# Kernel tuning notes

Measured on AMD Instinct MI355X. Metric: run time of the kernel, lower is better.

## Reference

```python
import math
import jax, jax.numpy as jnp
from jax import lax

D_MODEL = 1024
BATCH = 16
SEQ = 256
DEPTH = 2
DEC_BATCH = 8
DEC_SEQ = 4096
PAST_LEN = 256

GRID_W = 64
EPS = 1e-6
GATE_FLOOR = 1e-30
GDN_HEADS = 4
GDN_DK = 64
GDN_DV = 64
GDN_CONV = 5
GDN_CHUNK = 64
GDN_QK = GDN_HEADS * GDN_DK
GDN_W = GDN_HEADS * GDN_DV
GDN_CONV_CH = 2 * GDN_QK + GDN_W
HG_HEADS = 4
HG_DK = 64
HG_DV = 64
HG_CHUNK = 64
HG_QK = HG_HEADS * HG_DK
HG_W = HG_HEADS * HG_DV
MLA_HEADS = 4
MLA_Q_RANK = 384
MLA_KV_RANK = 256
MLA_NOPE = 128
MLA_ROPE = 64
MLA_DV = 128
MLA_QK = MLA_NOPE + MLA_ROPE
MLA_W = MLA_HEADS * MLA_DV
ROPE_BASE = 10000.0
Q_BLOCK = 128
MIX_W = GDN_W + HG_W + MLA_W
IN_SIZES = (GDN_QK, GDN_QK, GDN_W, GDN_W, 2 * GDN_HEADS, 2 * GDN_HEADS,
            HG_QK, HG_W, 2 * HG_QK, HG_W,
            MLA_Q_RANK, MLA_KV_RANK, MLA_ROPE)
IN_DIM = sum(IN_SIZES)
D_FF = -(-8 * D_MODEL // (3 * 256)) * 256


F32 = jnp.float32


def _split(x, sizes):
    out, off = [], 0
    for s in sizes:
        out.append(x[..., off:off + s])
        off += s
    return out


def rmsnorm(x, w):
    xf = x.astype(F32)
    y = xf * lax.rsqrt(jnp.mean(xf * xf, axis=-1, keepdims=True) + EPS)
    return (y * w.astype(F32)).astype(x.dtype)


def l2norm(x):
    return x * lax.rsqrt(jnp.sum(x * x, axis=-1, keepdims=True) + EPS)


def centred_dwconv(x, w):
    k = w.shape[-1]
    return lax.conv_general_dilated(
        x, w.T[:, None, :].astype(x.dtype), window_strides=(1,),
        padding=[(k // 2, k // 2)], dimension_numbers=('NWC', 'WIO', 'NWC'),
        feature_group_count=x.shape[-1])


def axial_rope(n):
    rows = n // GRID_W
    row = jnp.repeat(jnp.arange(rows, dtype=F32), GRID_W)
    col = jnp.tile(jnp.arange(GRID_W, dtype=F32), rows)
    nf = MLA_ROPE // 4
    inv = ROPE_BASE ** (-jnp.arange(nf, dtype=F32) / nf)
    ang = jnp.stack([row[:, None] * inv, col[:, None] * inv], axis=1)
    return jnp.cos(ang), jnp.sin(ang)


def apply_rope(x, cos, sin):
    xs = x.astype(F32).reshape(x.shape[:-1] + (2, 2, MLA_ROPE // 4))
    x1, x2 = xs[..., 0, :], xs[..., 1, :]
    out = jnp.stack([x1 * cos - x2 * sin, x2 * cos + x1 * sin], axis=-2)
    return out.reshape(x.shape).astype(x.dtype)


def _heads_first(t, n_chunks, chunk):
    b, _, h = t.shape[:3]
    t = t.reshape((b, n_chunks, chunk, h) + t.shape[3:])
    return t.transpose((0, 3, 1, 2) + tuple(range(4, t.ndim)))


def gdn_scan(q, k, v, g, beta, s0):
    bsz, t_len, h, dk = q.shape
    dv = v.shape[-1]
    c = GDN_CHUNK
    n = t_len // c
    qb = _heads_first(q * dk ** -0.5, n, c)
    kb = _heads_first(k, n, c)
    vb = _heads_first(v, n, c)
    gc = jnp.cumsum(_heads_first(g, n, c), axis=-1)
    bt = _heads_first(beta, n, c)[..., None]
    idx = jnp.arange(c)
    incl = idx[:, None] >= idx[None, :]
    strict = idx[:, None] > idx[None, :]
    diff = gc[..., :, None] - gc[..., None, :]
    decay = jnp.where(incl, jnp.exp(jnp.where(incl, diff, 0.0)), 0.0)
    k_beta = kb * bt
    m = jnp.where(strict, jnp.einsum('bhnik,bhnjk->bhnij', k_beta, kb) * decay, 0.0)
    a_mat = m + jnp.eye(c, dtype=m.dtype)
    rhs = jnp.concatenate([vb * bt, k_beta * jnp.exp(gc)[..., None]], axis=-1)
    sol = lax.linalg.triangular_solve(a_mat, rhs, left_side=True, lower=True, unit_diagonal=True)
    u, w = sol[..., :dv], sol[..., dv:]
    att = jnp.where(incl, jnp.einsum('bhnik,bhnjk->bhnij', qb, kb) * decay, 0.0)
    q_dec = qb * jnp.exp(gc)[..., None]
    k_tail = kb * jnp.exp(gc[..., -1:] - gc)[..., None]
    g_last = jnp.exp(gc[..., -1])

    def step(s, xs):
        att_i, u_i, w_i, qd_i, kt_i, gl_i = xs
        v_new = u_i - jnp.einsum('bhck,bhkv->bhcv', w_i, s)
        o = jnp.einsum('bhck,bhkv->bhcv', qd_i, s) + jnp.einsum('bhij,bhjv->bhiv', att_i, v_new)
        s = s * gl_i[..., None, None] + jnp.einsum('bhck,bhcv->bhkv', kt_i, v_new)
        return s, o

    xs = tuple(jnp.moveaxis(a, 2, 0) for a in (att, u, w, q_dec, k_tail, g_last))
    s_fin, o = lax.scan(step, s0.astype(F32), xs)
    return o.transpose(1, 0, 3, 2, 4).reshape(bsz, t_len, h, dv), s_fin


def hgrn_scan(q, k, v, logf, s0):
    bsz, t_len, h, _ = q.shape
    dv = v.shape[-1]
    c = HG_CHUNK
    n = t_len // c
    idx = jnp.arange(c)
    causal = (idx[:, None] >= idx[None, :])[:, :, None]

    def step(s, xs):
        qc, kc, vc, lf = xs
        bc = jnp.cumsum(lf, axis=2)
        diff = bc[:, :, :, None, :] - bc[:, :, None, :, :]
        dec = jnp.where(causal, jnp.exp(jnp.where(causal, diff, 0.0)), 0.0)
        att = jnp.einsum('bhtk,bhtsk,bhsk->bhts', qc, dec, kc)
        o = jnp.einsum('bhts,bhsv->bhtv', att, vc) + jnp.einsum('bhtk,bhkv->bhtv', qc * jnp.exp(bc), s)
        bl = bc[:, :, -1, :]
        s = s * jnp.exp(bl)[..., None] + jnp.einsum('bhsk,bhsv->bhkv', kc * jnp.exp(bl[:, :, None, :] - bc), vc)
        return s, o

    xs = tuple(jnp.moveaxis(_heads_first(a, n, c), 2, 0) for a in (q, k, v, logf))
    s_fin, o = lax.scan(step, s0.astype(F32), xs)
    return o.transpose(1, 0, 3, 2, 4).reshape(bsz, t_len, h, dv), s_fin


def _flip(t):
    return jnp.flip(t, axis=1)


def gdn_mixer(q, k, v, z, a, b, conv_w, a_log, dt_bias, norm_w, s_fwd, s_bwd):
    bsz, t_len, _ = q.shape
    qkv = jax.nn.silu(centred_dwconv(jnp.concatenate([q, k, v], axis=-1), conv_w)).astype(F32)
    q, k, v = _split(qkv, (GDN_QK, GDN_QK, GDN_W))
    q = l2norm(q.reshape(bsz, t_len, GDN_HEADS, GDN_DK))
    k = l2norm(k.reshape(bsz, t_len, GDN_HEADS, GDN_DK))
    v = v.reshape(bsz, t_len, GDN_HEADS, GDN_DV)
    a = a.astype(F32).reshape(bsz, t_len, 2, GDN_HEADS)
    b = b.astype(F32).reshape(bsz, t_len, 2, GDN_HEADS)
    g = -jnp.exp(a_log.astype(F32)) * jax.nn.softplus(a + dt_bias.astype(F32))
    beta = jax.nn.sigmoid(b)
    o_f, sf = gdn_scan(q, k, v, g[:, :, 0], beta[:, :, 0], s_fwd)
    o_b, sb = gdn_scan(_flip(q), _flip(k), _flip(v), _flip(g[:, :, 1]), _flip(beta[:, :, 1]), s_bwd)
    o = o_f + _flip(o_b)
    o = rmsnorm(o, norm_w) * jax.nn.silu(z.astype(F32).reshape(bsz, t_len, GDN_HEADS, GDN_DV))
    return o.reshape(bsz, t_len, GDN_W), sf, sb


def hgrn_mixer(q, i, f, g, lb, norm_w, s_fwd, s_bwd):
    bsz, t_len, _ = q.shape
    q = q.astype(F32).reshape(bsz, t_len, HG_HEADS, HG_DK)
    v = i.astype(F32).reshape(bsz, t_len, HG_HEADS, HG_DV)
    f = f.astype(F32).reshape(bsz, t_len, 2, HG_HEADS, HG_DK)
    lb = lb.astype(F32).reshape(HG_HEADS, HG_DK)
    gate = lb + (1.0 - lb) * jax.nn.sigmoid(f)
    logf = jnp.log(jnp.maximum(gate, GATE_FLOOR))
    k = (1.0 - lb) * jax.nn.sigmoid(-f)
    o_f, sf = hgrn_scan(q, k[:, :, 0], v, logf[:, :, 0], s_fwd)
    o_b, sb = hgrn_scan(_flip(q), _flip(k[:, :, 1]), _flip(v), _flip(logf[:, :, 1]), s_bwd)
    o = o_f + _flip(o_b)
    o = rmsnorm(o, norm_w) * jax.nn.sigmoid(g.astype(F32).reshape(bsz, t_len, HG_HEADS, HG_DV))
    return o.reshape(bsz, t_len, HG_W), sf, sb


def mla_keys(c_kv, k_rope, w_ukv):
    bsz, s_len, _ = c_kv.shape
    kv = (c_kv @ w_ukv).reshape(bsz, s_len, MLA_HEADS, MLA_NOPE + MLA_DV)
    k = jnp.concatenate([kv[..., :MLA_NOPE],
                         jnp.broadcast_to(k_rope[:, :, None, :], (bsz, s_len, MLA_HEADS, MLA_ROPE))], axis=-1)
    return k, kv[..., MLA_NOPE:]


def blocked_attention(q, k, v):
    bsz, t_len, h, dq = q.shape
    nb = t_len // Q_BLOCK
    scale = dq ** -0.5
    qb = q.reshape(bsz, nb, Q_BLOCK, h, dq).transpose(1, 0, 2, 3, 4)

    def one_block(qi):
        s = jnp.einsum('bqhd,bshd->bhqs', qi, k, preferred_element_type=F32) * scale
        p = jax.nn.softmax(s, axis=-1)
        return jnp.einsum('bhqs,bshd->bqhd', p.astype(v.dtype), v)

    o = lax.map(one_block, qb)
    return o.transpose(1, 0, 2, 3, 4).reshape(bsz, t_len, h, v.shape[-1])


def trunk_layer(x, cond, p, gdn_s0, hgrn_s0, rope, ctx_ckv, ctx_kr):
    bsz, t_len, _ = x.shape
    mod = (jax.nn.silu(cond) @ p['w_ada'] + p['b_ada'])[:, None, :]
    sh1, sc1, gt1, sh2, sc2, gt2 = jnp.split(mod, 6, axis=-1)
    h = rmsnorm(x, p['g_pre_mix']) * (1.0 + sc1) + sh1
    (gq, gk, gv, gz, ga, gb, hq, hi, hf, hg, mcq, mckv, mkr) = _split(h @ p['w_in'], IN_SIZES)
    o_gdn, gsf, gsb = gdn_mixer(gq, gk, gv, gz, ga, gb, p['gdn_conv_w'], p['gdn_a_log'],
                                p['gdn_dt_bias'], p['gdn_norm_w'], gdn_s0[:, 0], gdn_s0[:, 1])
    o_hg, hsf, hsb = hgrn_mixer(hq, hi, hf, hg, p['hgrn_lb'], p['hgrn_norm_w'],
                                hgrn_s0[:, 0], hgrn_s0[:, 1])
    q = (rmsnorm(mcq, p['mla_q_norm_w']) @ p['mla_w_uq']).reshape(bsz, t_len, MLA_HEADS, MLA_QK)
    c_kv = rmsnorm(mckv, p['mla_kv_norm_w'])
    if rope is None:
        k, v = mla_keys(c_kv, mkr, p['mla_w_ukv'])
    else:
        cos, sin = rope
        q = jnp.concatenate([q[..., :MLA_NOPE],
                             apply_rope(q[..., MLA_NOPE:], cos[:, None], sin[:, None])], axis=-1)
        k_lat, v_lat = mla_keys(c_kv, apply_rope(mkr, cos, sin), p['mla_w_ukv'])
        k_ctx, v_ctx = mla_keys(ctx_ckv, ctx_kr, p['mla_w_ukv'])
        k = jnp.concatenate([k_lat, k_ctx], axis=1)
        v = jnp.concatenate([v_lat, v_ctx], axis=1)
    o_mla = blocked_attention(q, k, v).reshape(bsz, t_len, MLA_W)
# ... rest of the reference not shown
```

## Files before the change

### kernel.hip

```cpp
#include <hip/hip_runtime.h>
#include <hip/hip_cooperative_groups.h>
#include <cstdio>
namespace cg = cooperative_groups;

typedef unsigned short u16;
using bf16x8 = __attribute__((ext_vector_type(8))) short;
using f32x4  = __attribute__((ext_vector_type(4))) float;

#define T_CTX 4096
#define T_ALL 36864
#define PW 3072
#define DFF 2816
#define LDS_BYTES 73728
#define NTHR 256

#define P_GQKV 0
#define P_GZ 768
#define P_HQ 1024
#define P_HI 1280
#define P_HF 1536
#define P_HG 2048
#define P_MCQ 2304
#define P_MCKV 2688
#define P_MKR 2944
// ... 180 lines not shown
    u16* hp = dst + (size_t)t * 1024;
#pragma unroll
    for (int i = 0; i < 4; ++i) {
      float4 gp = *(const float4*)(gpre + i * 256 + lane * 4);
      float4 s1 = *(const float4*)(sh + i * 256 + lane * 4);
      float4 c1 = *(const float4*)(sc + i * 256 + lane * 4);
      float h0 = x[i * 4 + 0] * rstd * gp.x * (1.f + c1.x) + s1.x;
      float h1 = x[i * 4 + 1] * rstd * gp.y * (1.f + c1.y) + s1.y;
      float h2 = x[i * 4 + 2] * rstd * gp.z * (1.f + c1.z) + s1.z;
      float h3 = x[i * 4 + 3] * rstd * gp.w * (1.f + c1.w) + s1.w;
      uint2 o;
      o.x = (unsigned)f2bf(h0) | ((unsigned)f2bf(h1) << 16);
      o.y = (unsigned)f2bf(h2) | ((unsigned)f2bf(h3) << 16);
      *(uint2*)(hp + i * 256 + lane * 4) = o;
    }
  }
}

__device__ __forceinline__ void unpack8(const uint4 v, float (&f)[8]);
__device__ __forceinline__ uint4 pack8(const float (&f)[8]);
__device__ __forceinline__ void rowpass_b0(const Params& p, int l) {
  const int tidl = tid_l();
  const int lane = tidl & 63, w = tidl >> 6;
  for (int t = blockIdx.x * 4 + w; t < T_ALL + 2048; t += gridDim.x * 4) {
    if (t >= T_ALL) {
      const int r = t - T_ALL, b = r >> 8, s = r & 255;
      if (lane < 32) {
        const float* ck = p.cache_ckv + (((size_t)b * 2 + l) * 256 + s) * 256 + lane * 8;
        const float4 x0 = *(const float4*)ck, x1 = *(const float4*)(ck + 4);
        const float f[8] = {x0.x, x0.y, x0.z, x0.w, x1.x, x1.y, x1.z, x1.w};
        *(uint4*)(p.CKVC + (size_t)r * 256 + lane * 8) = pack8(f);
      } else if (lane < 40) {
        const float* kr = p.cache_kr + (((size_t)b * 2 + l) * 256 + s) * 64 + (lane - 32) * 8;
        const float4 x0 = *(const float4*)kr, x1 = *(const float4*)(kr + 4);
        const float f[8] = {x0.x, x0.y, x0.z, x0.w, x1.x, x1.y, x1.z, x1.w};
        *(uint4*)(p.KRC + (size_t)r * 64 + (lane - 32) * 8) = pack8(f);
      }
      continue;
    }
    u16* pr = p.P + (size_t)t * PW;
    {
      float f[8]; float ss = 0.f;
      if (lane < 48) {
        unpack8(*(const uint4*)(pr + P_MCQ + lane * 8), f);
#pragma unroll
        for (int i = 0; i < 8; ++i) ss += f[i] * f[i];
      }
      ss = wave_sum(ss);
      const float rstd = rsqrtf(ss * (1.f / 384.f) + 1e-6f);
      if (lane < 48) {
        const float* wq = p.mla_q_norm_w + l * 384 + lane * 8;
        const float4 w0 = *(const float4*)wq, w1 = *(const float4*)(wq + 4);
        f[0] *= rstd * w0.x; f[1] *= rstd * w0.y; f[2] *= rstd * w0.z; f[3] *= rstd * w0.w;
        f[4] *= rstd * w1.x; f[5] *= rstd * w1.y; f[6] *= rstd * w1.z; f[7] *= rstd * w1.w;
        *(uint4*)(pr + P_MCQ + lane * 8) = pack8(f);
      }
    }
    {
      float f[8]; float ss = 0.f;
      if (lane < 32) {
        unpack8(*(const uint4*)(pr + P_MCKV + lane * 8), f);
#pragma unroll
        for (int i = 0; i < 8; ++i) ss += f[i] * f[i];
      }
      ss = wave_sum(ss);
      const float rstd = rsqrtf(ss * (1.f / 256.f) + 1e-6f);
      if (lane < 32) {
        const float* wk = p.mla_kv_norm_w + l * 256 + lane * 8;
        const float4 w0 = *(const float4*)wk, w1 = *(const float4*)(wk + 4);
        f[0] *= rstd * w0.x; f[1] *= rstd * w0.y; f[2] *= rstd * w0.z; f[3] *= rstd * w0.w;
        f[4] *= rstd * w1.x; f[5] *= rstd * w1.y; f[6] *= rstd * w1.z; f[7] *= rstd * w1.w;
        *(uint4*)(pr + P_MCKV + lane * 8) = pack8(f);
        if (t < T_CTX) {
          const int b = t >> 8, s = t & 255;
          float* op = p.out + OUT_CKV + (((size_t)b * 2 + l) * 256 + s) * 256 + lane * 8;
          *(float4*)op = make_float4(f[0], f[1], f[2], f[3]);
          *(float4*)(op + 4) = make_float4(f[4], f[5], f[6], f[7]);
        }
      }
    }
    {
      float v = bf2f(pr[P_MKR + lane]);
      if (t < T_CTX) {
        int b = t >> 8, s = t & 255;
        p.out[OUT_KR + (((size_t)b * 2 + l) * 256 + s) * 64 + lane] = v;
      } else {
        int pos = (t - T_CTX) & 4095;
        int axis = lane >> 5, half = (lane >> 4) & 1, f = lane & 15;
        float posf = axis == 0 ? (float)(pos >> 6) : (float)(pos & 63);
        float inv = exp2f(-(float)f * (13.287712379549449f / 16.f));
        float ang = posf * inv;
        float sn, cs;
        __sincosf(ang, &sn, &cs);
        float other = __shfl_xor(v, 16);
        float o = half == 0 ? v * cs - other * sn : v * cs + other * sn;
        pr[P_MKR + lane] = f2bf(o);
      }
    }
  }
}

#define P_QH 2304
#define P_KH 2560
__device__ __forceinline__ void rowpass_b2(const Params& p, int l) {
  const int tidl = tid_l();
  const int lane = tidl & 63, w = tidl >> 6;
  float cw[8][5], cv[8][5];
#pragma unroll
  for (int e = 0; e < 8; ++e)
#pragma unroll
    for (int j = 0; j < 5; ++j) {
      cw[e][j] = p.gdn_conv_w[((size_t)l * 768 + 8 * lane + e) * 5 + j];
      cv[e][j] = p.gdn_conv_w[((size_t)l * 768 + 512 + 8 * (lane & 31) + e) * 5 + j];
    }
  u16* VH = p.HQ + (size_t)T_ALL * 768;
  for (int t = blockIdx.x * 4 + w; t < T_ALL; t += gridDim.x * 4) {
    const int len = t < T_CTX ? 256 : 4096;
    const int tau = t < T_CTX ? (t & 255) : ((t - T_CTX) & 4095);
    float y[8], yv[8];
#pragma unroll
    for (int e = 0; e < 8; ++e) { y[e] = 0.f; yv[e] = 0.f; }
#pragma unroll
    for (int j = 0; j < 5; ++j) {
      const int tt = tau + j - 2;
      if (tt >= 0 && tt < len) {
        const u16* pr = p.P + (size_t)(t + j - 2) * PW;
        float f[8];
        unpack8(*(const uint4*)(pr + 8 * lane), f);
#pragma unroll
        for (int e = 0; e < 8; ++e) y[e] += cw[e][j] * f[e];
        if (lane < 32) {
          unpack8(*(const uint4*)(pr + 512 + 8 * lane), f);
#pragma unroll
          for (int e = 0; e < 8; ++e) yv[e] += cv[e][j] * f[e];
        }
      }
    }
    float ss = 0.f;
#pragma unroll
    for (int e = 0; e < 8; ++e) { y[e] = siluf_(y[e]); yv[e] = siluf_(yv[e]); ss += y[e] * y[e]; }
    ss += __shfl_xor(ss, 1); ss += __shfl_xor(ss, 2); ss += __shfl_xor(ss, 4);
    const float rn = rsqrtf(ss + 1e-6f) * (lane < 32 ? 0.125f : 1.f);
#pragma unroll
    for (int e = 0; e < 8; ++e) y[e] *= rn;
    *(uint4*)(p.P + (size_t)t * PW + P_QH + 8 * lane) = pack8(y);
    if (lane < 32) *(uint4*)(VH + (size_t)t * 256 + 8 * lane) = pack8(yv);
  }
}

__device__ __forceinline__ void unpack8(const uint4 v, float (&f)[8]) {
  f[0] = bf2f((u16)(v.x & 0xffff)); f[1] = bf2f((u16)(v.x >> 16)); f[2] = bf2f((u16)(v.y & 0xffff)); f[3] = bf2f((u16)(v.y >> 16));
  f[4] = bf2f((u16)(v.z & 0xffff)); f[5] = bf2f((u16)(v.z >> 16)); f[6] = bf2f((u16)(v.w & 0xffff)); f[7] = bf2f((u16)(v.w >> 16));
}
__device__ __forceinline__ uint4 pack8(const float (&f)[8]) {
  uint4 o;
  o.x = (unsigned)f2bf(f[0]) | ((unsigned)f2bf(f[1]) << 16); o.y = (unsigned)f2bf(f[2]) | ((unsigned)f2bf(f[3]) << 16);
  o.z = (unsigned)f2bf(f[4]) | ((unsigned)f2bf(f[5]) << 16); o.w = (unsigned)f2bf(f[6]) | ((unsigned)f2bf(f[7]) << 16);
  return o;
}
__device__ __forceinline__ void rowpass_c2(const Params& p, int l) {
  const int tidl = tid_l();
  const int lane = tidl & 63, w = tidl >> 6;
  const int hl = lane & 31, isH = lane >> 5;
  const float* nw = (isH ? p.hgrn_norm_w : p.gdn_norm_w) + l * 64 + (hl & 7) * 8;
  const float4 w0 = *(const float4*)(nw), w1 = *(const float4*)(nw + 4);
  const float wv[8] = {w0.x, w0.y, w0.z, w0.w, w1.x, w1.y, w1.z, w1.w};
  for (int t = blockIdx.x * 4 + w; t < T_ALL; t += gridDim.x * 4) {
    u16* mr = p.MIX + (size_t)t * 1024;
    const u16* pr = p.P + (size_t)t * PW;
    const u16* qr = p.HQ + (size_t)t * 768;
    const uint4 vf = *(const uint4*)(mr + isH * 512 + hl * 8);
    const uint4 vb = *(const uint4*)(mr + isH * 512 + 256 + hl * 8);
    const uint4 vg = *(const uint4*)(pr + (isH ? P_HG : P_GZ) + hl * 8);
    const int c0 = lane * 8;
    const uint4 vo = *(const uint4*)(qr + (c0 >> 7) * 192 + (c0 & 127));
    float f[8], bb[8], g[8];
    unpack8(vf, f); unpack8(vb, bb); unpack8(vg, g);
    float ss = 0.f;
#pragma unroll
    for (int i = 0; i < 8; ++i) { f[i] += bb[i]; ss += f[i] * f[i]; }
    ss += __shfl_xor(ss, 1); ss += __shfl_xor(ss, 2); ss += __shfl_xor(ss, 4);
    const float rn = rsqrtf(ss * (1.f / 64.f) + 1e-6f);
#pragma unroll
    for (int i = 0; i < 8; ++i) f[i] = f[i] * rn * wv[i] * (isH ? sigmoidf_(g[i]) : siluf_(g[i]));
    __threadfence_block();
    *(uint4*)(mr + isH * 256 + hl * 8) = pack8(f);
    *(uint4*)(mr + 512 + c0) = vo;
  }
}

__device__ __forceinline__ void gemm128(const u16* __restrict__ A, int lda, const u16* __restrict__ B, int ldb, int K,
                                        u16* lds, f32x4 (&acc)[4][4]) {
  const int tid = tid_l(), lane = tid & 63, w = tid >> 6, wm = w >> 1, wn = w & 1;
  const int r16 = lane & 15, g4 = lane >> 4;
#pragma unroll
  for (int i = 0; i < 4; ++i)
#pragma unroll
    for (int j = 0; j < 4; ++j) acc[i][j] = f32x4{0.f, 0.f, 0.f, 0.f};
  const int lrow = tid >> 3, lkc = tid & 7;
  const u16* ap = A + (size_t)lrow * lda + lkc * 8;
  const u16* bp = B + (size_t)lrow * ldb + lkc * 8;
  const size_t sa32 = (size_t)32 * lda, sb32 = (size_t)32 * ldb;
  uint4 ra0 = *(const uint4*)(ap), ra1 = *(const uint4*)(ap + sa32), ra2 = *(const uint4*)(ap + 2 * sa32), ra3 = *(const uint4*)(ap + 3 * sa32);
  uint4 rb0 = *(const uint4*)(bp), rb1 = *(const uint4*)(bp + sb32), rb2 = *(const uint4*)(bp + 2 * sb32), rb3 = *(const uint4*)(bp + 3 * sb32);
  const int woff = lrow * 64 + ((lkc ^ (lrow & 7)) * 8);
  const int sw = r16 & 7;
  const int fa0 = (wm * 64 + r16) * 64 + ((g4 ^ sw) * 8);
  const int fa1 = (wm * 64 + r16) * 64 + (((4 + g4) ^ sw) * 8);
  const int fb0 = 128 * 64 + (wn * 64 + r16) * 64 + ((g4 ^ sw) * 8);
  const int fb1 = 128 * 64 + (wn * 64 + r16) * 64 + (((4 + g4) ^ sw) * 8);
  const int nk = K >> 6;
  __syncthreads();
  {
    u16* wa = lds + woff; u16* wb = lds + 128 * 64 + woff;
    *(uint4*)(wa) = ra0; *(uint4*)(wa + 32 * 64) = ra1; *(uint4*)(wa + 64 * 64) = ra2; *(uint4*)(wa + 96 * 64) = ra3;
    *(uint4*)(wb) = rb0; *(uint4*)(wb + 32 * 64) = rb1; *(uint4*)(wb + 64 * 64) = rb2; *(uint4*)(wb + 96 * 64) = rb3;
  }
  if (nk > 1) {
    const u16* a2 = ap + 64; const u16* b2 = bp + 64;
    ra0 = *(const uint4*)(a2); ra1 = *(const uint4*)(a2 + sa32); ra2 = *(const uint4*)(a2 + 2 * sa32); ra3 = *(const uint4*)(a2 + 3 * sa32);
    rb0 = *(const uint4*)(b2); rb1 = *(const uint4*)(b2 + sb32); rb2 = *(const uint4*)(b2 + 2 * sb32); rb3 = *(const uint4*)(b2 + 3 * sb32);
  }
  __syncthreads();
  for (int kt = 0; kt < nk; ++kt) {
    const u16* cur = lds + (kt & 1) * (256 * 64);
    if (kt + 1 < nk) {
      u16* nxt = lds + ((kt + 1) & 1) * (256 * 64);
      u16* wa = nxt + woff; u16* wb = nxt + 128 * 64 + woff;
      *(uint4*)(wa) = ra0; *(uint4*)(wa + 32 * 64) = ra1; *(uint4*)(wa + 64 * 64) = ra2; *(uint4*)(wa + 96 * 64) = ra3;
      *(uint4*)(wb) = rb0; *(uint4*)(wb + 32 * 64) = rb1; *(uint4*)(wb + 64 * 64) = rb2; *(uint4*)(wb + 96 * 64) = rb3;
      if (kt + 2 < nk) {
        const u16* a2 = ap + (kt + 2) * 64; const u16* b2 = bp + (kt + 2) * 64;
        ra0 = *(const uint4*)(a2); ra1 = *(const uint4*)(a2 + sa32); ra2 = *(const uint4*)(a2 + 2 * sa32); ra3 = *(const uint4*)(a2 + 3 * sa32);
        rb0 = *(const uint4*)(b2); rb1 = *(const uint4*)(b2 + sb32); rb2 = *(const uint4*)(b2 + 2 * sb32); rb3 = *(const uint4*)(b2 + 3 * sb32);
      }
    }
    {
      const u16* pa0 = cur + fa0; const u16* pa1 = cur + fa1; const u16* pb0 = cur + fb0; const u16* pb1 = cur + fb1;
      bf16x8 a0 = *(const bf16x8*)(pa0), a1 = *(const bf16x8*)(pa0 + 16 * 64), a2 = *(const bf16x8*)(pa0 + 32 * 64), a3 = *(const bf16x8*)(pa0 + 48 * 64);
      bf16x8 b0 = *(const bf16x8*)(pb0), b1 = *(const bf16x8*)(pb0 + 16 * 64), b2 = *(const bf16x8*)(pb0 + 32 * 64), b3 = *(const bf16x8*)(pb0 + 48 * 64);
      bf16x8 c0 = *(const bf16x8*)(pa1), c1 = *(const bf16x8*)(pa1 + 16 * 64), c2 = *(const bf16x8*)(pa1 + 32 * 64), c3 = *(const bf16x8*)(pa1 + 48 * 64);
      bf16x8 d0 = *(const bf16x8*)(pb1), d1 = *(const bf16x8*)(pb1 + 16 * 64), d2 = *(const bf16x8*)(pb1 + 32 * 64), d3 = *(const bf16x8*)(pb1 + 48 * 64);
      __builtin_amdgcn_sched_barrier(0);
#define G128_MM(j, bj, x0, x1, x2, x3) do { \
        acc[0][j] = __builtin_amdgcn_mfma_f32_16x16x32_bf16(bj, x0, acc[0][j], 0, 0, 0); \
        acc[1][j] = __builtin_amdgcn_mfma_f32_16x16x32_bf16(bj, x1, acc[1][j], 0, 0, 0); \
        acc[2][j] = __builtin_amdgcn_mfma_f32_16x16x32_bf16(bj, x2, acc[2][j], 0, 0, 0); \
        acc[3][j] = __builtin_amdgcn_mfma_f32_16x16x32_bf16(bj, x3, acc[3][j], 0, 0, 0); } while (0)
      __builtin_amdgcn_s_setprio(1);
      G128_MM(0, b0, a0, a1, a2, a3); G128_MM(1, b1, a0, a1, a2, a3); G128_MM(2, b2, a0, a1, a2, a3); G128_MM(3, b3, a0, a1, a2, a3);
      G128_MM(0, d0, c0, c1, c2, c3); G128_MM(1, d1, c0, c1, c2, c3); G128_MM(2, d2, c0, c1, c2, c3); G128_MM(3, d3, c0, c1, c2, c3);
      __builtin_amdgcn_s_setprio(0);
    }
    __syncthreads();
  }
}
__device__ __forceinline__ uint2 pack4(f32x4 v) {
  uint2 o;
  o.x = (unsigned)f2bf(v[0]) | ((unsigned)f2bf(v[1]) << 16);
  o.y = (unsigned)f2bf(v[2]) | ((unsigned)f2bf(v[3]) << 16);
  return o;
}

__device__ __forceinline__ void gemm256(const u16* __restrict__ A, int lda, const u16* __restrict__ B, int ldb, int K,
                                        u16* lds, f32x4 (&acc)[8][4]) {
  const int tid = tid_l(), lane = tid & 63, w = tid >> 6, wm = w >> 1, wn = w & 1;
  const int r16 = lane & 15, g4 = lane >> 4;
#pragma unroll
  for (int i = 0; i < 8; ++i)
#pragma unroll
    for (int j = 0; j < 4; ++j) acc[i][j] = f32x4{0.f, 0.f, 0.f, 0.f};
  const int lrow = tid >> 2, lkc = tid & 3;
  const u16* ap = A + (size_t)lrow * lda + lkc * 8;
  const u16* bp = B + (size_t)lrow * ldb + lkc * 8;
  const size_t sa64 = (size_t)64 * lda, sb64 = (size_t)64 * ldb;
  const int woff = lrow * 32 + ((lkc ^ ((lrow >> 1) & 3)) * 8);
  const int fsw = (g4 ^ ((r16 >> 1) & 3)) * 8;
  const int faoff = (wm * 128 + r16) * 32 + fsw;
  const int fboff = 256 * 32 + (wn * 64 + r16) * 32 + fsw;
  const int nk = K >> 5;
  const int BUF = 384 * 32;
  uint4 xa0, xa1, xa2, xa3, xb0, xb1;
  uint4 ya0, ya1, ya2, ya3, yb0, yb1;
#define G256_LOAD(P, st) do { const u16* a2_ = ap + (st) * 32; const u16* b2_ = bp + (st) * 32; \
    P##a0 = *(const uint4*)(a2_); P##a1 = *(const uint4*)(a2_ + sa64); P##a2 = *(const uint4*)(a2_ + 2 * sa64); P##a3 = *(const uint4*)(a2_ + 3 * sa64); \
    P##b0 = *(const uint4*)(b2_); P##b1 = *(const uint4*)(b2_ + sb64); } while (0)
#define G256_STORE(P, buf) do { u16* wa_ = lds + (buf) * BUF + woff; u16* wb_ = wa_ + 256 * 32; \
    *(uint4*)(wa_) = P##a0; *(uint4*)(wa_ + 64 * 32) = P##a1; *(uint4*)(wa_ + 128 * 32) = P##a2; *(uint4*)(wa_ + 192 * 32) = P##a3; \
    *(uint4*)(wb_) = P##b0; *(uint4*)(wb_ + 64 * 32) = P##b1; } while (0)
#define G256_MM(i, af) do { \
      acc[i][0] = __builtin_amdgcn_mfma_f32_16x16x32_bf16(bf0, af, acc[i][0], 0, 0, 0); \
      acc[i][1] = __builtin_amdgcn_mfma_f32_16x16x32_bf16(bf1, af, acc[i][1], 0, 0, 0); \
      acc[i][2] = __builtin_amdgcn_mfma_f32_16x16x32_bf16(bf2, af, acc[i][2], 0, 0, 0); \
      acc[i][3] = __builtin_amdgcn_mfma_f32_16x16x32_bf16(bf3, af, acc[i][3], 0, 0, 0); } while (0)
#define G256_COMPUTE(buf) do { const u16* fa_ = lds + (buf) * BUF + faoff; const u16* fb_ = lds + (buf) * BUF + fboff; \
    bf16x8 bf0 = *(const bf16x8*)(fb_), bf1 = *(const bf16x8*)(fb_ + 16 * 32), bf2 = *(const bf16x8*)(fb_ + 32 * 32), bf3 = *(const bf16x8*)(fb_ + 48 * 32); \
    bf16x8 a0 = *(const bf16x8*)(fa_), a1 = *(const bf16x8*)(fa_ + 16 * 32), a2 = *(const bf16x8*)(fa_ + 32 * 32), a3 = *(const bf16x8*)(fa_ + 48 * 32); \
    __builtin_amdgcn_sched_barrier(0); __builtin_amdgcn_s_setprio(1); \
    G256_MM(0, a0); a0 = *(const bf16x8*)(fa_ + 64 * 32); __builtin_amdgcn_sched_barrier(0); \
    G256_MM(1, a1); a1 = *(const bf16x8*)(fa_ + 80 * 32); __builtin_amdgcn_sched_barrier(0); \
    G256_MM(2, a2); a2 = *(const bf16x8*)(fa_ + 96 * 32); __builtin_amdgcn_sched_barrier(0); \
    G256_MM(3, a3); a3 = *(const bf16x8*)(fa_ + 112 * 32); __builtin_amdgcn_sched_barrier(0); \
    G256_MM(4, a0); G256_MM(5, a1); G256_MM(6, a2); G256_MM(7, a3); __builtin_amdgcn_s_setprio(0); } while (0)
  G256_LOAD(x, 0);
  G256_LOAD(y, 1);
  __syncthreads();
  G256_STORE(x, 0);
  G256_LOAD(x, 2);
  __syncthreads();
  for (int kt = 0; kt < nk; kt += 2) {
    G256_STORE(y, 1);
    if (kt + 3 < nk) G256_LOAD(y, kt + 3);
    G256_COMPUTE(0);
    __syncthreads();
    if (kt + 2 < nk) {
      G256_STORE(x, 0);
      if (kt + 4 < nk) G256_LOAD(x, kt + 4);
    }
    G256_COMPUTE(1);
    __syncthreads();
  }
}

__device__ __forceinline__ void gemm192(const u16* __restrict__ A, int lda, const u16* __restrict__ B, int ldb, int K,
                                        u16* lds, f32x4 (&acc)[6][4]) {
  const int tid = tid_l(), lane = tid & 63, w = tid >> 6, wm = w >> 1, wn = w & 1;
  const int r16 = lane & 15, g4 = lane >> 4;
#pragma unroll
  for (int i = 0; i < 6; ++i)
#pragma unroll
    for (int j = 0; j < 4; ++j) acc[i][j] = f32x4{0.f, 0.f, 0.f, 0.f};
  const int lrow = tid >> 2, lkc = tid & 3;
  const u16* ap = A + (size_t)lrow * lda + lkc * 8;
  const u16* bp = B + (size_t)lrow * ldb + lkc * 8;
  const size_t sa64 = (size_t)64 * lda, sb64 = (size_t)64 * ldb;
  const int woff = lrow * 32 + ((lkc ^ ((lrow >> 1) & 3)) * 8);
  const int fsw = (g4 ^ ((r16 >> 1) & 3)) * 8;
  const int faoff = (wm * 96 + r16) * 32 + fsw;
  const int fboff = 192 * 32 + (wn * 64 + r16) * 32 + fsw;
  const int nk = K >> 5;
  const int BUF = 320 * 32;
  uint4 xa0, xa1, xa2, xb0, xb1;
  uint4 ya0, ya1, ya2, yb0, yb1;
#define G192_LOAD(P, st) do { const u16* a2_ = ap + (st) * 32; const u16* b2_ = bp + (st) * 32; \
    P##a0 = *(const uint4*)(a2_); P##a1 = *(const uint4*)(a2_ + sa64); P##a2 = *(const uint4*)(a2_ + 2 * sa64); \
    P##b0 = *(const uint4*)(b2_); P##b1 = *(const uint4*)(b2_ + sb64); } while (0)
#define G192_STORE(P, buf) do { u16* wa_ = lds + (buf) * BUF + woff; u16* wb_ = wa_ + 192 * 32; \
    *(uint4*)(wa_) = P##a0; *(uint4*)(wa_ + 64 * 32) = P##a1; *(uint4*)(wa_ + 128 * 32) = P##a2; \
    *(uint4*)(wb_) = P##b0; *(uint4*)(wb_ + 64 * 32) = P##b1; } while (0)
#define G192_COMPUTE(buf) do { const u16* fa_ = lds + (buf) * BUF + faoff; const u16* fb_ = lds + (buf) * BUF + fboff; \
    bf16x8 bf0 = *(const bf16x8*)(fb_), bf1 = *(const bf16x8*)(fb_ + 16 * 32), bf2 = *(const bf16x8*)(fb_ + 32 * 32), bf3 = *(const bf16x8*)(fb_ + 48 * 32); \
    bf16x8 a0 = *(const bf16x8*)(fa_), a1 = *(const bf16x8*)(fa_ + 16 * 32), a2 = *(const bf16x8*)(fa_ + 32 * 32), a3 = *(const bf16x8*)(fa_ + 48 * 32); \
    __builtin_amdgcn_sched_barrier(0); __builtin_amdgcn_s_setprio(1); \
    G256_MM(0, a0); a0 = *(const bf16x8*)(fa_ + 64 * 32); __builtin_amdgcn_sched_barrier(0); \
    G256_MM(1, a1); a1 = *(const bf16x8*)(fa_ + 80 * 32); __builtin_amdgcn_sched_barrier(0); \
    G256_MM(2, a2); G256_MM(3, a3); G256_MM(4, a0); G256_MM(5, a1); __builtin_amdgcn_s_setprio(0); } while (0)
  G192_LOAD(x, 0);
  G192_LOAD(y, 1);
  __syncthreads();
  G192_STORE(x, 0);
  G192_LOAD(x, 2);
  __syncthreads();
  for (int kt = 0; kt < nk; kt += 2) {
    G192_STORE(y, 1);
    if (kt + 3 < nk) G192_LOAD(y, kt + 3);
    G192_COMPUTE(0);
    __syncthreads();
    if (kt + 2 < nk) {
      G192_STORE(x, 0);
      if (kt + 4 < nk) G192_LOAD(x, kt + 4);
    }
    G192_COMPUTE(1);
    __syncthreads();
  }
}
#define GEMM256_RC const int tde = tid_l(); const int rb = ((tde >> 6) >> 1) * 128 + (tde & 15), cb = ((tde >> 6) & 1) * 64 + ((tde & 63) >> 4) * 4;
#define GEMM_RC const int tde = tid_l(); const int rb = ((tde >> 6) >> 1) * 64 + (tde & 15), cb = ((tde >> 6) & 1) * 64 + ((tde & 63) >> 4) * 4;


__device__ __forceinline__ bool tile_at(int r, int Mt, int Nt, int& mt, int& nt) {
  const int x = blockIdx.x & 7, j = blockIdx.x >> 3, bpx = gridDim.x >> 3;
  const int mpx = Mt >> 3;
  const int q = r * bpx + j;
  if (q >= mpx * Nt) return false;
  const int full = (Nt >> 3) * (mpx * 8);
  int cb, rem, wcb;
  if (q < full) { cb = q / (mpx * 8); rem = q - cb * mpx * 8; wcb = 8; }
  else { cb = Nt >> 3; rem = q - full; wcb = Nt - cb * 8; }
  mt = x * mpx + rem / wcb;
  nt = cb * 8 + rem % wcb;
  return true;
}

__device__ __forceinline__ void phase_a(const Params& p, int l, u16* lds) {
  const u16* Bw = p.WinT + (size_t)l * 3072 * 1024;
  int mt, nt;
  for (int r = 0; tile_at(r, 144, 24, mt, nt); ++r) {
    const int m0 = mt * 256, n0 = nt * 128;
    f32x4 acc[8][4];
    gemm256(p.HQ + (size_t)m0 * 1024, 1024, Bw + (size_t)n0 * 1024, 1024, 1024, lds, acc);
    { GEMM256_RC
#pragma unroll
      for (int mi = 0; mi < 8; ++mi) {
        const int row = m0 + rb + mi * 16;
#pragma unroll
        for (int ni = 0; ni < 4; ++ni) {
          const int col = n0 + cb + ni * 16;
          *(uint2*)(p.P + (size_t)row * PW + col) = pack4(acc[mi][ni]);
          if (col >= P_GA && col < P_GA + 16)
            *(float4*)(p.GAB + (size_t)row * 16 + (col - P_GA)) = make_float4(acc[mi][ni][0], acc[mi][ni][1], acc[mi][ni][2], acc[mi][ni][3]);
        }
      }
    }
  }
}

__device__ __forceinline__ void phase_b1(const Params& p, int l, u16* lds) {
  int mt, nt;
  for (int pass = 0; pass < 2; ++pass) {
  for (int r = 0; tile_at(r, pass == 0 ? 288 : 304, pass == 0 ? 6 : 8, mt, nt); ++r) {
    if (pass == 0) {
      const int m0 = mt * 128, n0 = nt * 128;
      const float qscale = 0.07216878364870322f * 1.4426950408889634f;
      f32x4 acc[4][4];
      gemm128(p.P + (size_t)m0 * PW + P_MCQ, PW, p.WuqT + (size_t)l * 768 * 384 + (size_t)n0 * 384, 384, 384, lds, acc);
      { GEMM_RC
        const int g4 = (tde & 63) >> 4;
        const int cw0 = n0 + cb - g4 * 4;
        const bool ropew = ((cw0 >> 6) % 3) == 2 && m0 >= T_CTX;
#pragma unroll
        for (int mi = 0; mi < 4; ++mi) {
          const int row = m0 + rb + mi * 16;
          f32x4 v0 = acc[mi][0], v1 = acc[mi][1], v2 = acc[mi][2], v3 = acc[mi][3];
          if (ropew) {
            const int pos = (row - T_CTX) & 4095;
#pragma unroll
            for (int r = 0; r < 4; ++r) {
              const float inv = exp2f(-(float)(g4 * 4 + r) * (13.287712379549449f / 16.f));
              float s0, c0, s1, c1;
              __sincosf((float)(pos >> 6) * inv, &s0, &c0);
              __sincosf((float)(pos & 63) * inv, &s1, &c1);
              const float a0 = v0[r] * c0 - v1[r] * s0, a1 = v1[r] * c0 + v0[r] * s0;
              const float b0 = v2[r] * c1 - v3[r] * s1, b1 = v3[r] * c1 + v2[r] * s1;
              v0[r] = a0; v1[r] = a1; v2[r] = b0; v3[r] = b1;
            }
          }
          u16* qp = p.HQ + (size_t)row * 768 + n0 + cb;
          *(uint2*)(qp) = pack4(v0 * qscale); *(uint2*)(qp + 16) = pack4(v1 * qscale);
          *(uint2*)(qp + 32) = pack4(v2 * qscale); *(uint2*)(qp + 48) = pack4(v3 * qscale);
        }
      }
    } else {
      const int m0 = mt * 128, n0 = nt * 128;
      const u16* Ap; int lda;
      if (mt < 288) { Ap = p.P + (size_t)m0 * PW + P_MCKV; lda = PW; }
      else { Ap = p.CKVC + (size_t)(m0 - T_ALL) * 256; lda = 256; }
      f32x4 acc[4][4];
      gemm128(Ap, lda, p.WukvT + (size_t)l * 1024 * 256 + (size_t)n0 * 256, 256, 256, lds, acc);
      { GEMM_RC
#pragma unroll
        for (int mi = 0; mi < 4; ++mi) {
          const int row = m0 + rb + mi * 16;
          u16* vb; int vst;
          if (row < T_CTX) { int b = row >> 8, pos = row & 255; vb = p.VTC + (size_t)(b * 4) * 128 * 256 + pos; vst = 256; }
          else if (row < T_ALL) { int b = (row - T_CTX) >> 12, pos = (row - T_CTX) & 4095; vb = p.VTL + (size_t)(b * 4) * 128 * 4352 + pos; vst = 4352; }
          else { int b = (row - T_ALL) >> 8, pos = 4096 + ((row - T_ALL) & 255); vb = p.VTL + (size_t)(b * 4) * 128 * 4352 + pos; vst = 4352; }
#pragma unroll
          for (int ni = 0; ni < 4; ++ni) {
            const int col = n0 + cb + ni * 16;
            const int h = col >> 8, wi = col & 255;
            if (wi < 128) {
              *(uint2*)(p.KN + (size_t)row * 512 + h * 128 + wi) = pack4(acc[mi][ni]);
            } else {
              u16* dst = vb + (size_t)(h * 128 + (wi - 128)) * vst;
#pragma unroll
              for (int r = 0; r < 4; ++r) dst[(size_t)r * vst] = f2bf(acc[mi][ni][r]);
            }
          }
        }
      }
    }
  }
  }
}

__device__ __forceinline__ void phase_gemm_y(const u16* A, int lda, const u16* B, int K, int N, u16* Y, int ldy, u16* lds) {
  int mt, nt;
  for (int r = 0; tile_at(r, 192, N / 128, mt, nt); ++r) {
    const int m0 = mt * 192, n0 = nt * 128;
    f32x4 acc[6][4];
    gemm192(A + (size_t)m0 * lda, lda, B + (size_t)n0 * K, K, K, lds, acc);
    {
      const int tde = tid_l();
      const int rb = ((tde >> 6) >> 1) * 96 + (tde & 15), cb = ((tde >> 6) & 1) * 64 + ((tde & 63) >> 4) * 4;
#pragma unroll
      for (int mi = 0; mi < 6; ++mi)
#pragma unroll
        for (int ni = 0; ni < 4; ++ni)
          *(uint2*)(Y + (size_t)(m0 + rb + mi * 16) * ldy + n0 + cb + ni * 16) = pack4(acc[mi][ni]);
    }
  }
}

__device__ __forceinline__ void phase_e(const Params& p, int l, u16* lds) {
  const u16* Bw = p.WfiT + (size_t)l * 5632 * 1024;
  int mt, nt;
  for (int r = 0; tile_at(r, 144, 44, mt, nt); ++r) {
    const int m0 = mt * 256, n0 = nt * 128;
    f32x4 acc[8][4];
    gemm256(p.MIX + (size_t)m0 * 1024, 1024, Bw + (size_t)n0 * 1024, 1024, 1024, lds, acc);
    { GEMM256_RC
      const int g4x4 = ((tde & 63) >> 4) * 4;
      const int hc0 = ((n0 + cb - g4x4) >> 1) + g4x4;
#pragma unroll
      for (int mi = 0; mi < 8; ++mi)
#pragma unroll
        for (int ni = 0; ni < 2; ++ni) {
          f32x4 hv;
#pragma unroll
          for (int r = 0; r < 4; ++r) hv[r] = siluf_(acc[mi][ni][r]) * acc[mi][ni + 2][r];
          *(uint2*)(p.P + (size_t)(m0 + rb + mi * 16) * DFF + hc0 + ni * 16) = pack4(hv);
        }
    }
  }
}

#define KST 208
#define VST 80
#define PST 80
__device__ __forceinline__ void attn_item(const Params& p, int latent, int b, int h, int qb, unsigned char* smraw, int dummy = 0) {
  u16* sK = (u16*)smraw;
  u16* sV = sK + 64 * KST;
  u16* sP = sV + 128 * VST;
  const int tid = tid_l(), lane = tid & 63, w = tid >> 6, r16 = lane & 15, g4 = lane >> 4;
  const int nkeys = latent ? 4352 : 256;
  const int krow0 = latent ? T_CTX + b * 4096 : b * 256;
  const int tq0 = krow0 + qb * 128;
  const u16* vt = latent ? p.VTL + (size_t)((b * 4 + h) * 128) * 4352 : p.VTC + (size_t)((b * 4 + h) * 128) * 256;
  u16* sPw = sP + w * 32 * PST;
  bf16x8 q[2][6];
#pragma unroll
  for (int mi = 0; mi < 2; ++mi)
#pragma unroll
    for (int ks = 0; ks < 6; ++ks)
      q[mi][ks] = *(const bf16x8*)(p.HQ + (size_t)(tq0 + w * 32 + mi * 16 + r16) * 768 + h * 192 + ks * 32 + g4 * 8);
  f32x4 o[2][8];
  float mrow[2], lrow[2];
#pragma unroll
  for (int mi = 0; mi < 2; ++mi) {
#pragma unroll
    for (int nd = 0; nd < 8; ++nd) o[mi][nd] = f32x4{0.f, 0.f, 0.f, 0.f};
    mrow[mi] = -1e30f; lrow[mi] = 0.f;
  }
  const int lkey = tid >> 2, lpart = tid & 3;
  const int ldv = tid >> 1, lhalf = tid & 1;
  const int ntile = nkeys >> 6;
  uint4 k0, k1, k2, k3, k4, k5;
  {
    const int pos = lkey;
    const u16* srcn = p.KN + (size_t)(krow0 + pos) * 512 + h * 128 + lpart * 8;
    const u16* srcr = p.P + (size_t)(krow0 + pos) * PW + P_MKR + lpart * 8;
    k0 = *(const uint4*)(srcn); k1 = *(const uint4*)(srcn + 32); k2 = *(const uint4*)(srcn + 64); k3 = *(const uint4*)(srcn + 96);
    k4 = *(const uint4*)(srcr); k5 = *(const uint4*)(srcr + 32);
  }
  for (int kt = 0; kt < ntile; ++kt) {
    __syncthreads();
    {
      u16* dk = sK + lkey * KST + lpart * 8;
      *(uint4*)(dk) = k0; *(uint4*)(dk + 32) = k1; *(uint4*)(dk + 64) = k2; *(uint4*)(dk + 96) = k3;
      *(uint4*)(dk + 128) = k4; *(uint4*)(dk + 160) = k5;
    }
    const u16* sv = vt + (size_t)ldv * nkeys + kt * 64 + lhalf * 32;
    const uint4 v0 = *(const uint4*)(sv), v1 = *(const uint4*)(sv + 8), v2 = *(const uint4*)(sv + 16), v3 = *(const uint4*)(sv + 24);
    __syncthreads();
    f32x4 s[2][4];
#pragma unroll
    for (int mi = 0; mi < 2; ++mi)
#pragma unroll
      for (int ni = 0; ni < 4; ++ni) s[mi][ni] = f32x4{0.f, 0.f, 0.f, 0.f};
#pragma unroll
    for (int ks = 0; ks < 6; ++ks)
#pragma unroll
      for (int ni = 0; ni < 4; ++ni) {
        bf16x8 kf = *(const bf16x8*)(sK + (ni * 16 + r16) * KST + ks * 32 + g4 * 8);
        s[0][ni] = __builtin_amdgcn_mfma_f32_16x16x32_bf16(kf, q[0][ks], s[0][ni], 0, 0, 0);
        s[1][ni] = __builtin_amdgcn_mfma_f32_16x16x32_bf16(kf, q[1][ks], s[1][ni], 0, 0, 0);
      }
#pragma unroll
    for (int mi = 0; mi < 2; ++mi) {
      float mx = -1e30f;
#pragma unroll
      for (int ni = 0; ni < 4; ++ni)
#pragma unroll
        for (int r = 0; r < 4; ++r) mx = fmaxf(mx, s[mi][ni][r]);
      mx = fmaxf(mx, __shfl_xor(mx, 16)); mx = fmaxf(mx, __shfl_xor(mx, 32));
      const float mnew = fmaxf(mrow[mi], mx);
      const float alpha = __builtin_amdgcn_exp2f(mrow[mi] - mnew);
      mrow[mi] = mnew;
      float ps = 0.f;
#pragma unroll
      for (int ni = 0; ni < 4; ++ni) {
        f32x4 pv;
#pragma unroll
        for (int r = 0; r < 4; ++r) { pv[r] = __builtin_amdgcn_exp2f(s[mi][ni][r] - mnew); ps += pv[r]; }
        *(uint2*)(sPw + (mi * 16 + r16) * PST + ni * 16 + g4 * 4) = pack4(pv);
      }
      ps += __shfl_xor(ps, 16); ps += __shfl_xor(ps, 32);
      lrow[mi] = lrow[mi] * alpha + ps;
#pragma unroll
      for (int nd = 0; nd < 8; ++nd) o[mi][nd] *= alpha;
    }
    {
      u16* dvp = sV + ldv * VST + lhalf * 32;
      *(uint4*)(dvp) = v0; *(uint4*)(dvp + 8) = v1; *(uint4*)(dvp + 16) = v2; *(uint4*)(dvp + 24) = v3;
    }
    __syncthreads();
    if (kt + 1 < ntile) {
      const int pos = (kt + 1) * 64 + lkey;
      const bool own = (!latent) || pos < 4096;
      const int row = own ? krow0 + pos : T_ALL + b * 256 + (pos - 4096);
      const u16* srcn = p.KN + (size_t)row * 512 + h * 128 + lpart * 8;
      const u16* srcr = own ? p.P + (size_t)(krow0 + pos) * PW + P_MKR + lpart * 8
                            : p.KRC + (size_t)(b * 256 + pos - 4096) * 64 + lpart * 8;
// ... 664 lines not shown
```

Before: 6.074 ms.

## Triple-buffer LDS in the 256-row GEMM and preload next-tile fragments before barrier

Measured after the change: 6.071 ms. Within noise of the previous version (-0.0%).

```diff
diff --git a/kernel.hip b/kernel.hip
--- a/kernel.hip
+++ b/kernel.hip
@@ -506,23 +506,35 @@
     G256_MM(2, a2); a2 = *(const bf16x8*)(fa_ + 96 * 32); __builtin_amdgcn_sched_barrier(0); \
     G256_MM(3, a3); a3 = *(const bf16x8*)(fa_ + 112 * 32); __builtin_amdgcn_sched_barrier(0); \
     G256_MM(4, a0); G256_MM(5, a1); G256_MM(6, a2); G256_MM(7, a3); __builtin_amdgcn_s_setprio(0); } while (0)
+  bf16x8 bf0, bf1, bf2, bf3, a0, a1, a2, a3;
+#define G3_PRELOAD(buf) do { const u16* fa_ = lds + (buf) * BUF + faoff; const u16* fb_ = lds + (buf) * BUF + fboff; \
+    bf0 = *(const bf16x8*)(fb_); bf1 = *(const bf16x8*)(fb_ + 16 * 32); bf2 = *(const bf16x8*)(fb_ + 32 * 32); bf3 = *(const bf16x8*)(fb_ + 48 * 32); \
+    a0 = *(const bf16x8*)(fa_); a1 = *(const bf16x8*)(fa_ + 16 * 32); a2 = *(const bf16x8*)(fa_ + 32 * 32); a3 = *(const bf16x8*)(fa_ + 48 * 32); } while (0)
+#define G3_COMPUTE(buf) do { const u16* fa_ = lds + (buf) * BUF + faoff; \
+    __builtin_amdgcn_sched_barrier(0); __builtin_amdgcn_s_setprio(1); \
+    G256_MM(0, a0); a0 = *(const bf16x8*)(fa_ + 64 * 32); __builtin_amdgcn_sched_barrier(0); \
+    G256_MM(1, a1); a1 = *(const bf16x8*)(fa_ + 80 * 32); __builtin_amdgcn_sched_barrier(0); \
+    G256_MM(2, a2); a2 = *(const bf16x8*)(fa_ + 96 * 32); __builtin_amdgcn_sched_barrier(0); \
+    G256_MM(3, a3); a3 = *(const bf16x8*)(fa_ + 112 * 32); __builtin_amdgcn_sched_barrier(0); \
+    G256_MM(4, a0); G256_MM(5, a1); G256_MM(6, a2); G256_MM(7, a3); __builtin_amdgcn_s_setprio(0); \
+    __builtin_amdgcn_sched_barrier(0); } while (0)
+#define G3_STAGE(i, SET) do { \
+    if (kt + (i) + 2 < nk) G256_STORE(SET, ((i) + 2) % 3); \
+    if (kt + (i) + 4 < nk) G256_LOAD(SET, kt + (i) + 4); \
+    if (kt + (i) < nk) G3_COMPUTE((i) % 3); \
+    if (kt + (i) + 1 < nk) G3_PRELOAD(((i) + 1) % 3); \
+    __syncthreads(); } while (0)
   G256_LOAD(x, 0);
   G256_LOAD(y, 1);
   __syncthreads();
   G256_STORE(x, 0);
   G256_LOAD(x, 2);
-  __syncthreads();
-  for (int kt = 0; kt < nk; kt += 2) {
-    G256_STORE(y, 1);
-    if (kt + 3 < nk) G256_LOAD(y, kt + 3);
-    G256_COMPUTE(0);
-    __syncthreads();
-    if (kt + 2 < nk) {
-      G256_STORE(x, 0);
-      if (kt + 4 < nk) G256_LOAD(x, kt + 4);
-    }
-    G256_COMPUTE(1);
-    __syncthreads();
+  G256_STORE(y, 1);
+  G256_LOAD(y, 3);
+  __syncthreads();
+  G3_PRELOAD(0);
+  for (int kt = 0; kt < nk; kt += 6) {
+    G3_STAGE(0, x); G3_STAGE(1, y); G3_STAGE(2, x); G3_STAGE(3, y); G3_STAGE(4, x); G3_STAGE(5, y);
   }
 }
 
```
